# Kernel tuning notes

Measured on AMD Instinct MI355X. Metric: run time of the kernel, lower is better.

Reference implementation:

```python
import math
import jax, jax.numpy as jnp
from jax import lax
import numpy as np

D_MODEL = 1024
BATCH = 16
SEQ = 256
DEPTH = 4
DEC_BATCH = 2
DEC_SEQ = 1024
PAST_LEN = 512

GRID_W = 64
N_EVEN = (DEPTH + 1) // 2
N_ODD = DEPTH // 2
Q_BLOCK = 128
ROPE_THETA = 10000.0
NORM_EPS = 1e-6
DH = 64
A_W = D_MODEL // 2
CONV_K = 31
H_B = D_MODEL // (4 * DH)
B_W = H_B * 2 * DH
H_C = D_MODEL // (2 * DH)
KV_C = H_C // 4
G_C = H_C // KV_C
C_W = H_C * DH
H_D = D_MODEL // (2 * DH)
KV_D = H_D // 4
G_D = H_D // KV_D
D_W = H_D * DH
WINDOW = 128

IN_E = 3 * A_W + 4 * B_W
OUT_E = A_W + B_W
SPLIT_E = [A_W, 2 * A_W, 3 * A_W, 3 * A_W + B_W, 3 * A_W + 2 * B_W, 3 * A_W + 3 * B_W]
IN_O = 2 * C_W + 2 * KV_C * DH + 2 * D_W + 2 * KV_D * DH
OUT_O = C_W + D_W
_o = np.cumsum([C_W, KV_C * DH, KV_C * DH, C_W, D_W, KV_D * DH, KV_D * DH])
SPLIT_O = [int(v) for v in _o]


F32 = jnp.float32


def rms_norm(x, g):
    xf = x.astype(F32)
    y = xf * lax.rsqrt(jnp.mean(xf * xf, axis=-1, keepdims=True) + NORM_EPS)
    return (y * g.astype(F32)).astype(x.dtype)


def layer_norm(x, g, b):
    xf = x.astype(F32)
    mu = jnp.mean(xf, axis=-1, keepdims=True)
    var = jnp.mean(jnp.square(xf - mu), axis=-1, keepdims=True)
    y = (xf - mu) * lax.rsqrt(var + NORM_EPS) * g.astype(F32) + b.astype(F32)
    return y.astype(x.dtype)


def rope_2d(x):
    T, d = x.shape[1], x.shape[-1]
    rows = T // GRID_W
    nf = d // 4
    row = jnp.repeat(jnp.arange(rows), GRID_W).astype(F32)
    col = jnp.tile(jnp.arange(GRID_W), rows).astype(F32)
    inv = ROPE_THETA ** (-jnp.arange(nf, dtype=F32) / nf)
    ang = jnp.stack([row[:, None] * inv, col[:, None] * inv], axis=1)
    ang = ang.reshape((T,) + (1,) * (x.ndim - 3) + (2, nf))
    cos, sin = jnp.cos(ang), jnp.sin(ang)
    xr = x.astype(F32).reshape(x.shape[:-1] + (2, 2, nf))
    x1, x2 = xr[..., 0, :], xr[..., 1, :]
    out = jnp.stack([x1 * cos - x2 * sin, x2 * cos + x1 * sin], axis=-2)
    return out.reshape(x.shape).astype(x.dtype)


def over_query_blocks(fn, q):
    b, T = q.shape[:2]
    nb = T // Q_BLOCK
    qb = jnp.moveaxis(q.reshape((b, nb, Q_BLOCK) + q.shape[2:]), 1, 0)
    ob = lax.map(fn, qb)
    return jnp.moveaxis(ob, 0, 1).reshape((b, T) + ob.shape[3:])


def diff_attend(q, k, v, lam):
    s = jnp.einsum('bqhcd,bkhcd->bhcqk', q, k).astype(F32) * (q.shape[-1] ** -0.5)
    p = jax.nn.softmax(s, axis=-1)
    w = p[:, :, 0] - lam * p[:, :, 1]
    return jnp.einsum('bhqk,bkhv->bqhv', w.astype(v.dtype), v)


def gqa_attend(q, k, v, sink=None):
    s = jnp.einsum('bqngd,bknd->bngqk', q, k).astype(F32) * (q.shape[-1] ** -0.5)
    if sink is None:
        p = jax.nn.softmax(s, axis=-1)
    else:
        sk = jnp.broadcast_to(sink.astype(F32)[None, :, :, None, None], s.shape[:-1] + (1,))
        p = jax.nn.softmax(jnp.concatenate([s, sk], axis=-1), axis=-1)[..., :-1]
    return jnp.einsum('bngqk,bknd->bqngd', p.astype(v.dtype), v)


def banded_sink_attend(q, k, v, ck, cv, sink):
    b, T, N, G, d = q.shape
    nb = T // Q_BLOCK
    L = ck.shape[1]
    scale = d ** -0.5

    def band(a):
        ab = a.reshape(b, nb, Q_BLOCK, N, d)
        ap = jnp.pad(ab, ((0, 0), (1, 1), (0, 0), (0, 0), (0, 0)))
        return jnp.concatenate([ap[:, :-2], ap[:, 1:-1], ap[:, 2:]], axis=2)

    qb = jnp.moveaxis(q.reshape(b, nb, Q_BLOCK, N, G, d), 1, 0)
    kb = jnp.moveaxis(band(k), 1, 0)
    vb = jnp.moveaxis(band(v), 1, 0)
    blk = jnp.arange(nb)[:, None, None]
    qpos = blk * Q_BLOCK + jnp.arange(Q_BLOCK)[None, :, None]
    kpos = (blk - 1) * Q_BLOCK + jnp.arange(3 * Q_BLOCK)[None, None, :]
    valid = (jnp.abs(qpos - kpos) <= WINDOW) & (kpos >= 0) & (kpos < T)

    def one(args):
        qi, ki, vi, mi = args
        s_loc = jnp.einsum('bqngd,bknd->bngqk', qi, ki).astype(F32) * scale
        s_loc = jnp.where(mi[None, None, None], s_loc, -jnp.inf)
        s_ctx = jnp.einsum('bqngd,bknd->bngqk', qi, ck).astype(F32) * scale
        sk = jnp.broadcast_to(sink.astype(F32)[None, :, :, None, None], s_ctx.shape[:-1] + (1,))
        p = jax.nn.softmax(jnp.concatenate([s_ctx, s_loc, sk], axis=-1), axis=-1)
        p_ctx = p[..., :L].astype(v.dtype)
        p_loc = p[..., L:L + 3 * Q_BLOCK].astype(v.dtype)
        return (jnp.einsum('bngqk,bknd->bqngd', p_ctx, cv)
                + jnp.einsum('bngqk,bknd->bqngd', p_loc, vi))

    ob = lax.map(one, (qb, kb, vb, valid))
    return jnp.moveaxis(ob, 0, 1).reshape(b, T, N, G, d)


def even_mix(h, w_in, conv_w, conv_b, ln_g, ln_b, lam_vec, subln_g, w_out, lam_init, ctx_kv):
    b, T, _ = h.shape
    a_u, a_g, a_z, b_q, b_k, b_v, b_z = jnp.split(h @ w_in, SPLIT_E, axis=-1)
    a = a_u * jax.nn.sigmoid(a_g)
    a = lax.conv_general_dilated(a, conv_w[:, None, :].astype(a.dtype), window_strides=(1,),
                                 padding=[(CONV_K // 2, CONV_K // 2)],
                                 dimension_numbers=('NWC', 'WIO', 'NWC'),
                                 feature_group_count=A_W) + conv_b
    a = jax.nn.silu(layer_norm(a, ln_g, ln_b)) * jax.nn.silu(a_z)
    q = b_q.reshape(b, T, H_B, 2, DH)
    k = b_k.reshape(b, T, H_B, 2, DH)
    v = b_v.reshape(b, T, H_B, 2 * DH)
    lv = lam_vec.astype(F32)
    lam = jnp.exp(jnp.sum(lv[0] * lv[1])) - jnp.exp(jnp.sum(lv[2] * lv[3])) + lam_init
    if ctx_kv is None:
        keys, vals, new_kv = k, v, (k, v)
    else:
        q, k = rope_2d(q), rope_2d(k)
        keys = jnp.concatenate([ctx_kv[0], k], axis=1)
        vals = jnp.concatenate([ctx_kv[1], v], axis=1)
        new_kv = None
    o = over_query_blocks(lambda qb: diff_attend(qb, keys, vals, lam), q)
    o = rms_norm(o, subln_g) * (1.0 - lam_init)
    o = o.reshape(b, T, B_W) * jax.nn.silu(b_z)
    return jnp.concatenate([a, o], axis=-1) @ w_out, new_kv


def odd_mix(h, w_in, q_norm, k_norm, sink, w_out, ctx_kv):
    b, T, _ = h.shape
    c_q, c_k, c_v, c_z, d_q, d_k, d_v, d_z = jnp.split(h @ w_in, SPLIT_O, axis=-1)
    cq = rms_norm(c_q.reshape(b, T, KV_C, G_C, DH), q_norm)
    ck = rms_norm(c_k.reshape(b, T, KV_C, DH), k_norm)
    cv = c_v.reshape(b, T, KV_C, DH)
    dq = d_q.reshape(b, T, KV_D, G_D, DH)
    dk = d_k.reshape(b, T, KV_D, DH)
    dv = d_v.reshape(b, T, KV_D, DH)
    sk = sink.reshape(KV_D, G_D)
    if ctx_kv is None:
        oc = over_query_blocks(lambda qb: gqa_attend(qb, ck, cv), cq)
        od = over_query_blocks(lambda qb: gqa_attend(qb, dk, dv, sk), dq)
        new_kv = (ck, cv, dk, dv)
    else:
        cck, ccv, cdk, cdv = ctx_kv
        cq, ck, dq, dk = rope_2d(cq), rope_2d(ck), rope_2d(dq), rope_2d(dk)
        keys = jnp.concatenate([cck, ck], axis=1)
        vals = jnp.concatenate([ccv, cv], axis=1)
        oc = over_query_blocks(lambda qb: gqa_attend(qb, keys, vals), cq)
        od = banded_sink_attend(dq, dk, dv, cdk, cdv, sk)
        new_kv = None
    oc = oc.reshape(b, T, C_W) * jax.nn.silu(c_z)
    od = od.reshape(b, T, D_W) * jax.nn.silu(d_z)
    return jnp.concatenate([oc, od], axis=-1) @ w_out, new_kv


def modulation(cond, w_mod, b_mod):
    m = (jax.nn.silu(cond) @ w_mod + b_mod).reshape(-1, 1, 3 * D_MODEL)
    return jnp.split(m, 3, axis=-1)


def setup_inputs(seed: int = 0) -> dict:
    key = jax.random.key(seed)
    ks = iter(jax.random.split(key, 32))
    nrm = lambda shape, s=1.0: jax.random.normal(next(ks), shape, F32) * s
    return {
        'x_prompt': nrm((BATCH, SEQ, D_MODEL)),
        'x_sample': nrm((DEC_BATCH, DEC_SEQ, D_MODEL)),
        'cache_b_k': nrm((DEC_BATCH, N_EVEN, PAST_LEN, H_B, 2, DH)),
        'cache_b_v': nrm((DEC_BATCH, N_EVEN, PAST_LEN, H_B, 2 * DH)),
        'cache_c_k': nrm((DEC_BATCH, N_ODD, PAST_LEN, KV_C, DH)),
        'cache_c_v': nrm((DEC_BATCH, N_ODD, PAST_LEN, KV_C, DH)),
        'cache_d_k': nrm((DEC_BATCH, N_ODD, PAST_LEN, KV_D, DH)),
        'cache_d_v': nrm((DEC_BATCH, N_ODD, PAST_LEN, KV_D, DH)),
        'c': nrm((DEC_BATCH, D_MODEL)),
        'c_ctx': nrm((D_MODEL,)),
        'norm_pre': 1.0 + nrm((DEPTH, D_MODEL), 0.1),
        'norm_post': 1.0 + nrm((DEPTH, D_MODEL), 0.1),
        'w_mod': nrm((DEPTH, D_MODEL, 3 * D_MODEL), 0.5 * D_MODEL ** -0.5),
        'b_mod': nrm((DEPTH, 3 * D_MODEL), 0.02),
        'w_in_even': nrm((N_EVEN, D_MODEL, IN_E), D_MODEL ** -0.5),
        'a_conv_w': nrm((N_EVEN, CONV_K, A_W), CONV_K ** -0.5),
        'a_conv_b': nrm((N_EVEN, A_W), 0.02),
        'a_ln_g': 1.0 + nrm((N_EVEN, A_W), 0.1),
        'a_ln_b': nrm((N_EVEN, A_W), 0.02),
        'b_lambda': nrm((N_EVEN, 4, DH), 0.1),
        'b_subln_g': 1.0 + nrm((N_EVEN, 2 * DH), 0.1),
        'w_out_even': nrm((N_EVEN, OUT_E, D_MODEL), OUT_E ** -0.5),
        'w_in_odd': nrm((N_ODD, D_MODEL, IN_O), D_MODEL ** -0.5),
        'c_q_norm': 1.0 + nrm((N_ODD, DH), 0.1),
        'c_k_norm': 1.0 + nrm((N_ODD, DH), 0.1),
        'd_sink': nrm((N_ODD, H_D), 0.5),
        'w_out_odd': nrm((N_ODD, OUT_O, D_MODEL), OUT_O ** -0.5),
    }


def reference(x_prompt, x_sample, cache_b_k, cache_b_v, cache_c_k, cache_c_v, cache_d_k, cache_d_v,
              c, c_ctx, norm_pre, norm_post, w_mod, b_mod, w_in_even, a_conv_w, a_conv_b, a_ln_g,
              a_ln_b, b_lambda, b_subln_g, w_out_even, w_in_odd, c_q_norm, c_k_norm, d_sink,
              w_out_odd):
    xp, xs = x_prompt, x_sample
    nbk, nbv, nck, ncv, ndk, ndv = [], [], [], [], [], []
    for l in range(DEPTH):
        i = l // 2
        sh_p, sc_p, g_p = modulation(c_ctx, w_mod[l], b_mod[l])
        sh_s, sc_s, g_s = modulation(c, w_mod[l], b_mod[l])
        hp = rms_norm(xp, norm_pre[l]) * (1.0 + sc_p) + sh_p
        hs = rms_norm(xs, norm_pre[l]) * (1.0 + sc_s) + sh_s
        if l % 2 == 0:
            lam_init = 0.8 - 0.6 * math.exp(-0.3 * l)
            args = (w_in_even[i], a_conv_w[i], a_conv_b[i], a_ln_g[i], a_ln_b[i],
                    b_lambda[i], b_subln_g[i], w_out_even[i], lam_init)
            op, (kp, vp) = even_mix(hp, *args, None)
            os_, _ = even_mix(hs, *args, (cache_b_k[:, i], cache_b_v[:, i]))
            nbk.append(kp)
            nbv.append(vp)
        else:
            args = (w_in_odd[i], c_q_norm[i], c_k_norm[i], d_sink[i], w_out_odd[i])
            op, (ck, cv, dk, dv) = odd_mix(hp, *args, None)
            os_, _ = odd_mix(hs, *args, (cache_c_k[:, i], cache_c_v[:, i],
                                         cache_d_k[:, i], cache_d_v[:, i]))
            nck.append(ck)
            ncv.append(cv)
            ndk.append(dk)
            ndv.append(dv)
        xp = xp + g_p * rms_norm(op, norm_post[l])
        xs = xs + g_s * rms_norm(os_, norm_post[l])
    return (xp, xs, jnp.stack(nbk, axis=1), jnp.stack(nbv, axis=1), jnp.stack(nck, axis=1),
# ... rest of the reference not shown
```

## Files before the change

### kernel.hip

```cpp
#include <hip/hip_runtime.h>
#include <hip/hip_cooperative_groups.h>
#include <cstdio>
#include <cstdint>
namespace cg = cooperative_groups;

#define DI __device__ __forceinline__
typedef unsigned short bf16_t;
typedef short bf16x8 __attribute__((ext_vector_type(8)));
typedef short s16x4 __attribute__((ext_vector_type(4)));
typedef float f32x16 __attribute__((ext_vector_type(16)));
typedef float f32x4 __attribute__((ext_vector_type(4)));
typedef float f32x2 __attribute__((ext_vector_type(2)));
typedef unsigned u32x4 __attribute__((ext_vector_type(4)));
typedef unsigned u32x2 __attribute__((ext_vector_type(2)));
typedef __bf16 bf2_t __attribute__((ext_vector_type(2)));

DI unsigned pk2(float lo, float hi) { f32x2 v = {lo, hi}; return __builtin_bit_cast(unsigned, __builtin_convertvector(v, bf2_t)); }
DI float bf_lo(unsigned u) { return __uint_as_float(u << 16); }
DI float bf_hi(unsigned u) { return __uint_as_float(u & 0xffff0000u); }
DI f32x16 mfma32(bf16x8 a, bf16x8 b, f32x16 c) { return __builtin_amdgcn_mfma_f32_32x32x16_bf16(a, b, c, 0, 0, 0); }
DI float sigmoidf_(float x) { return __builtin_amdgcn_rcpf(1.0f + __expf(-x)); }
DI int opaque_tid() { int t = threadIdx.x; asm volatile("" : "+v"(t)); return t; }
template <int CTRL> DI float dpp_f(float v) { return __builtin_bit_cast(float, __builtin_amdgcn_update_dpp(0, __builtin_bit_cast(int, v), CTRL, 0xF, 0xF, true)); }
DI float wave_sum(float v) {
  v += dpp_f<0xB1>(v);
  v += dpp_f<0x4E>(v);
  v += dpp_f<0x141>(v);
  v += dpp_f<0x140>(v);
  v += __shfl_xor(v, 16);
  const auto sw = __builtin_amdgcn_permlane32_swap(__float_as_uint(v), __float_as_uint(v), false, false);
  return __uint_as_float(sw[0]) + __uint_as_float(sw[1]);
}

constexpr int NTOK = 6144, NP = 4096;
constexpr float EPS = 1e-6f;
constexpr size_t OFF_NBK = 6291456, OFF_NBV = 10485760, OFF_NCK = 14680064, OFF_NCV = 15728640, OFF_NDK = 16777216, OFF_NDV = 17825792;
constexpr size_t WS_CTR = 0;
constexpr size_t WS_BAR = 1024;
constexpr size_t WS_MOD = 16384;
constexpr size_t WS_WIE = WS_MOD + 147456;
constexpr size_t WS_WOE = WS_WIE + 14680064;
constexpr size_t WS_WIO = WS_WOE + 4194304;
constexpr size_t WS_WOO = WS_WIO + 10485760;
constexpr size_t WS_CBK = WS_WOO + 4194304;
constexpr size_t WS_CBV = WS_CBK + 2097152;
constexpr size_t WS_CCK = WS_CBV + 2097152;
constexpr size_t WS_CCV = WS_CCK + 524288;
constexpr size_t WS_CDK = WS_CCV + 524288;
constexpr size_t WS_CDV = WS_CDK + 524288;
constexpr size_t WS_H = WS_CDV + 524288;
constexpr size_t WS_QKV = WS_H + 12582912;
constexpr size_t WS_VT = WS_QKV + 37748736;
constexpr size_t WS_VTD = WS_VT + 1572864;
constexpr size_t WS_MIX = WS_VT + 6291456;
constexpr size_t WS_O = WS_MIX + 12582912;
constexpr size_t WS_END = WS_O + 25165824;

struct Params {
  const float* in[27];
  float* out;
  unsigned char* ws;
};

constexpr int NPHASE = 18;


#define XB_TMO      128
#define XB_XCNT(j)  (256  + 64 * (j))
#define XB_XSUB(j)  (1280 + 64 * (j))
#define XB_XGEN(j)  (2304 + 64 * (j))
#define XB_TOP      3328
#define XB_TOPGEN   3392
#define XCD_BAR_WORDS 3456
#define XB_SPIN_CAP (1u << 18)
#define LAS __attribute__((address_space(3)))
DI unsigned xb_ld(unsigned* p) { return __hip_atomic_load(p, __ATOMIC_RELAXED, __HIP_MEMORY_SCOPE_AGENT); }
DI unsigned xb_add(unsigned* p, unsigned v) { return __hip_atomic_fetch_add(p, v, __ATOMIC_RELAXED, __HIP_MEMORY_SCOPE_AGENT); }
DI unsigned xb_xcc_id() { return (unsigned)__builtin_amdgcn_s_getreg((3 << 11) | 20) & 0xFu; }
#define XB_SPIN(cond, bar) do { unsigned _sp = 0; while (cond) { __builtin_amdgcn_s_sleep(1); \
    if ((++_sp & 255u) == 0u) { if (xb_ld(&(bar)[XB_TMO])) break; if (_sp > XB_SPIN_CAP) { atomicAdd(&(bar)[XB_TMO], 1u); break; } } } } while (0)
struct XcdBarrier { unsigned* bar; unsigned x; volatile LAS unsigned* st; };
DI XcdBarrier xcd_barrier_post(unsigned* bar, volatile LAS unsigned* st) {
  XcdBarrier b; b.bar = bar; b.x = xb_xcc_id(); b.st = st;
  if (threadIdx.x == 0) (void)xb_add(&bar[XB_XCNT(b.x)], 1u);
  return b;
}
DI void xcd_barrier_complete(unsigned* bar, unsigned x, unsigned& nloc, unsigned& nx) {
  const unsigned G = gridDim.x * gridDim.y * gridDim.z;
  unsigned sum, cnt, mine, sp = 0u;
  for (;;) {
    sum = 0u; cnt = 0u; mine = 0u;
#pragma unroll
    for (unsigned j = 0; j < 16; ++j) { const unsigned c = xb_ld(&bar[XB_XCNT(j)]); sum += c; cnt += (c > 0u) ? 1u : 0u; mine = (j == x) ? c : mine; }
    if (sum == G) break;
    __builtin_amdgcn_s_sleep(1);
    if ((++sp & 255u) == 0u) { if (xb_ld(&bar[XB_TMO])) break; if (sp > XB_SPIN_CAP) { atomicAdd(&bar[XB_TMO], 1u); break; } }
  }
  nloc = mine > 0u ? mine : 1u; nx = cnt > 0u ? cnt : 1u;
}
DI void xcd_barrier(const XcdBarrier& b) {
  asm volatile("s_waitcnt vmcnt(0)" ::: "memory");
  __syncthreads();
  if (threadIdx.x == 0) {
    unsigned* bar = b.bar;
    __builtin_amdgcn_s_waitcnt(0);
    unsigned nloc = b.st[0], nx = b.st[1];
    if (nloc == 0u) { xcd_barrier_complete(bar, b.x, nloc, nx); b.st[0] = nloc; b.st[1] = nx; }
    const unsigned old = xb_add(&bar[XB_XSUB(b.x)], 1u);
    const unsigned gen = old / nloc;
    if (old + 1u == (gen + 1u) * nloc) {
      __builtin_amdgcn_fence(__ATOMIC_RELEASE, "agent");
      asm volatile("s_waitcnt vmcnt(0)" ::: "memory");
      const unsigned og = xb_add(&bar[XB_TOP], 1u);
      const unsigned tg = og / nx;
      if (og + 1u == (tg + 1u) * nx) xb_add(&bar[XB_TOPGEN], 1u);
      else XB_SPIN(xb_ld(&bar[XB_TOPGEN]) == tg, bar);
      __builtin_amdgcn_fence(__ATOMIC_ACQUIRE, "agent");
      xb_add(&bar[XB_XGEN(b.x)], 1u);
      asm volatile("s_waitcnt vmcnt(0)" ::: "memory");
    } else {
      XB_SPIN(xb_ld(&bar[XB_XGEN(b.x)]) == gen, bar);
      __builtin_amdgcn_fence(__ATOMIC_ACQUIRE, "agent");
      asm volatile("s_waitcnt vmcnt(0)" ::: "memory");
    }
  }
  __syncthreads();
}

template <bool PERMK>
DI void trans_tile(const float* __restrict__ src, int sstride, bf16_t* __restrict__ dst, int dstride, unsigned char* lds) {
  bf16_t* T = (bf16_t*)lds;
  const int tid = opaque_tid();
  __syncthreads();
#pragma unroll
  for (int ps = 0; ps < 4; ++ps) {
    const int ksrc = (tid >> 4) + 16 * ps, nn = (tid & 15) * 4;
    const int kk = PERMK ? ((ksrc & ~12) | ((ksrc & 4) << 1) | ((ksrc & 8) >> 1)) : ksrc;
    const f32x4 v = *(const f32x4*)(src + (size_t)ksrc * sstride + nn);
    const unsigned a = pk2(v[0], v[1]), b = pk2(v[2], v[3]);
    T[(nn + 0) * 66 + kk] = (bf16_t)(a & 0xffffu);
    T[(nn + 1) * 66 + kk] = (bf16_t)(a >> 16);
    T[(nn + 2) * 66 + kk] = (bf16_t)(b & 0xffffu);
    T[(nn + 3) * 66 + kk] = (bf16_t)(b >> 16);
  }
  __syncthreads();
  const int n = tid >> 2, ch = tid & 3;
  const unsigned* Tr = (const unsigned*)(T + n * 66 + ch * 16);
  u32x4 o0 = {Tr[0], Tr[1], Tr[2], Tr[3]}, o1 = {Tr[4], Tr[5], Tr[6], Tr[7]};
  u32x4* d = (u32x4*)(dst + (size_t)n * dstride + ch * 16);
  d[0] = o0; d[1] = o1;
}

DI void conv_tile4096(const float* __restrict__ src, bf16_t* __restrict__ dst) {
  const int tid = opaque_tid();
#pragma unroll
  for (int ps = 0; ps < 4; ++ps) {
    const int e = ps * 1024 + tid * 4;
    const f32x4 v = *(const f32x4*)(src + e);
    u32x2 o = {pk2(v[0], v[1]), pk2(v[2], v[3])};
    *(u32x2*)(dst + e) = o;
  }
}

DI void mod_tile(const Params& p, int t, unsigned char* lds) {
  const int l = t / 96, grp = t % 96;
  float* sc = (float*)lds;
  float* red = (float*)(lds + 12288);
  const int tid = opaque_tid();
  __syncthreads();
  for (int idx = tid; idx < 3072; idx += 256) {
    const int r = idx >> 10, k = idx & 1023;
    const float c = (r == 0) ? p.in[9][k] : p.in[8][(r - 1) * 1024 + k];
    sc[idx] = c / (1.0f + expf(-c));
  }
  __syncthreads();
  const int cg4 = tid & 7, kr = tid >> 3;
  const float* W = p.in[12] + (size_t)l * 1024 * 3072 + grp * 32 + cg4 * 4;
  f32x4 a0 = {0, 0, 0, 0}, a1 = {0, 0, 0, 0}, a2 = {0, 0, 0, 0};
#pragma unroll 8
  for (int ps = 0; ps < 32; ++ps) {
    const int k = kr + 32 * ps;
    const f32x4 wv = *(const f32x4*)(W + (size_t)k * 3072);
    a0 += sc[k] * wv; a1 += sc[1024 + k] * wv; a2 += sc[2048 + k] * wv;
  }
  float* rp = red + (kr * 8 + cg4) * 12;
  *(f32x4*)(rp) = a0; *(f32x4*)(rp + 4) = a1; *(f32x4*)(rp + 8) = a2;
  __syncthreads();
  if (tid < 96) {
    const int r = tid >> 5, c = tid & 31;
    float s = 0.f;
    for (int k2 = 0; k2 < 32; ++k2) s += red[(k2 * 8 + (c >> 2)) * 12 + r * 4 + (c & 3)];
    float* mod = (float*)(p.ws + WS_MOD);
    mod[(l * 3 + r) * 3072 + grp * 32 + c] = s + p.in[13][l * 3072 + grp * 32 + c];
  }
}

DI void wdesc(const Params& p, int u, const float*& src, int& ss, bf16_t*& dst) {
  if (u < 1792) {
    const int i = u / 896, v = u % 896, kt = v & 15, dt = v >> 4;
    const int sb = dt < 16 ? ((dt & 1) ? 8 + (dt >> 1) : (dt >> 1)) : dt;
    src = p.in[14] + (size_t)i * 1024 * 3584 + (size_t)kt * 64 * 3584 + sb * 64; ss = 3584;
    dst = (bf16_t*)(p.ws + WS_WIE) + (size_t)i * 3584 * 1024 + (size_t)dt * 64 * 1024 + kt * 64;
  } else if (u < 2304) {
    u -= 1792; const int i = u >> 8, v = u & 255, kt = v & 15, dt = v >> 4;
    src = p.in[21] + (size_t)i * 1024 * 1024 + (size_t)kt * 64 * 1024 + dt * 64; ss = 1024;
    dst = (bf16_t*)(p.ws + WS_WOE) + (size_t)i * 1024 * 1024 + (size_t)dt * 64 * 1024 + kt * 64;
  } else if (u < 3584) {
    u -= 2304; const int i = u / 640, v = u % 640, kt = v & 15, dt = v >> 4;
    src = p.in[22] + (size_t)i * 1024 * 2560 + (size_t)kt * 64 * 2560 + dt * 64; ss = 2560;
    dst = (bf16_t*)(p.ws + WS_WIO) + (size_t)i * 2560 * 1024 + (size_t)dt * 64 * 1024 + kt * 64;
  } else {
    u -= 3584; const int i = u >> 8, v = u & 255, kt = v & 15, dt = v >> 4;
    src = p.in[26] + (size_t)i * 1024 * 1024 + (size_t)kt * 64 * 1024 + dt * 64; ss = 1024;
    dst = (bf16_t*)(p.ws + WS_WOO) + (size_t)i * 1024 * 1024 + (size_t)dt * 64 * 1024 + kt * 64;
  }
}
DI void phase_prep(const Params& p, unsigned char* lds) {
  const int tid = opaque_tid();
  for (int t = blockIdx.x; t < 384; t += gridDim.x) mod_tile(p, t, lds);
  {
    bf16_t* T = (bf16_t*)lds;
    f32x4 cur[4], nxt[4];
    const float* src; int ss; bf16_t* dst;
    int u = blockIdx.x;
    if (u < 4096) {
      wdesc(p, u, src, ss, dst);
#pragma unroll
      for (int ps = 0; ps < 4; ++ps) cur[ps] = *(const f32x4*)(src + (size_t)((tid >> 4) + 16 * ps) * ss + (tid & 15) * 4);
    }
    while (u < 4096) {
      const int un = u + gridDim.x;
      bf16_t* dcur = dst;
      if (un < 4096) {
        wdesc(p, un, src, ss, dst);
#pragma unroll
        for (int ps = 0; ps < 4; ++ps) nxt[ps] = *(const f32x4*)(src + (size_t)((tid >> 4) + 16 * ps) * ss + (tid & 15) * 4);
      }
      __builtin_amdgcn_sched_barrier(0);
      __syncthreads();
#pragma unroll
      for (int ps = 0; ps < 4; ++ps) {
        const int kk = (tid >> 4) + 16 * ps, nn = (tid & 15) * 4;
        const unsigned a = pk2(cur[ps][0], cur[ps][1]), b2 = pk2(cur[ps][2], cur[ps][3]);
        T[(nn + 0) * 66 + kk] = (bf16_t)(a & 0xffffu);
        T[(nn + 1) * 66 + kk] = (bf16_t)(a >> 16);
        T[(nn + 2) * 66 + kk] = (bf16_t)(b2 & 0xffffu);
        T[(nn + 3) * 66 + kk] = (bf16_t)(b2 >> 16);
      }
      __syncthreads();
      {
        const int n = tid >> 2, ch = tid & 3;
        const unsigned* Tr = (const unsigned*)(T + n * 66 + ch * 16);
        u32x4 o0 = {Tr[0], Tr[1], Tr[2], Tr[3]}, o1 = {Tr[4], Tr[5], Tr[6], Tr[7]};
        u32x4* d = (u32x4*)(dcur + (size_t)n * 1024 + ch * 16);
        d[0] = o0; d[1] = o1;
      }
#pragma unroll
      for (int ps = 0; ps < 4; ++ps) cur[ps] = nxt[ps];
      u = un;
    }
  }
  for (int t = 4480 + blockIdx.x; t < 5248; t += gridDim.x) {
    if (t < 4864) {
      int u = t - 4480;
      if (u < 256) {
        const int bi = u >> 6, v = u & 63, kt = v & 7, ct = v >> 3;
        trans_tile<true>(p.in[3] + ((size_t)bi * 512 + kt * 64) * 512 + ct * 64, 512,
                   (bf16_t*)(p.ws + WS_CBV) + ((size_t)bi * 512 + ct * 64) * 512 + kt * 64, 512, lds);
      } else {
        const bool isd = u >= 320; u -= isd ? 320 : 256;
        const int bi = u >> 4, v = u & 15, kt = v & 7, ct = v >> 3;
        trans_tile<true>(p.in[isd ? 7 : 5] + ((size_t)bi * 512 + kt * 64) * 128 + ct * 64, 128,
                   (bf16_t*)(p.ws + (isd ? WS_CDV : WS_CCV)) + ((size_t)bi * 128 + ct * 64) * 512 + kt * 64, 512, lds);
      }
    } else {
      int u = t - 4864;
      if (u < 256) conv_tile4096(p.in[2] + (size_t)u * 4096, (bf16_t*)(p.ws + WS_CBK) + (size_t)u * 4096);
      else if (u < 320) conv_tile4096(p.in[4] + (size_t)(u - 256) * 4096, (bf16_t*)(p.ws + WS_CCK) + (size_t)(u - 256) * 4096);
      else conv_tile4096(p.in[6] + (size_t)(u - 320) * 4096, (bf16_t*)(p.ws + WS_CDK) + (size_t)(u - 320) * 4096);
    }
  }
}

DI void phase_post(const Params& p, int ldone, int lnext) {
  const int tid = opaque_tid(); const int lane = tid & 63, w = tid >> 6;
  const float* mod = (const float*)(p.ws + WS_MOD);
  const bf16_t* O = (const bf16_t*)(p.ws + WS_O);
  bf16_t* H = (bf16_t*)(p.ws + WS_H);
  for (int row = blockIdx.x * 4 + w; row < NTOK; row += gridDim.x * 4) {
    const int r = row < NP ? 0 : 1 + ((row - NP) >> 10);
    const float* xin = (ldone <= 0) ? (row < NP ? p.in[0] + (size_t)row * 1024 : p.in[1] + (size_t)(row - NP) * 1024) : p.out + (size_t)row * 1024;
    f32x4 x[4], gv[4], nv[4], shv[4], scv[4], npv[4]; u32x2 ov[4];
#pragma unroll
    for (int j = 0; j < 4; ++j) x[j] = *(const f32x4*)(xin + lane * 4 + 256 * j);
    if (ldone >= 0) {
      const float* g = mod + (size_t)(ldone * 3 + r) * 3072 + 2048;
      const float* np_ = p.in[11] + ldone * 1024;
#pragma unroll
      for (int j = 0; j < 4; ++j) { ov[j] = *(const u32x2*)(O + (size_t)row * 1024 + lane * 4 + 256 * j); gv[j] = *(const f32x4*)(g + lane * 4 + 256 * j); nv[j] = *(const f32x4*)(np_ + lane * 4 + 256 * j); }
    }
    if (lnext < 4) {
      const float* sh = mod + (size_t)(lnext * 3 + r) * 3072;
      const float* npre = p.in[10] + lnext * 1024;
#pragma unroll
      for (int j = 0; j < 4; ++j) { const int c = lane * 4 + 256 * j; shv[j] = *(const f32x4*)(sh + c); scv[j] = *(const f32x4*)(sh + 1024 + c); npv[j] = *(const f32x4*)(npre + c); }
    }
    __builtin_amdgcn_sched_barrier(0);
    if (ldone >= 0) {
      f32x4 o[4]; float ss = 0.f;
#pragma unroll
      for (int j = 0; j < 4; ++j) { o[j] = (f32x4){bf_lo(ov[j][0]), bf_hi(ov[j][0]), bf_lo(ov[j][1]), bf_hi(ov[j][1])}; ss += o[j][0] * o[j][0] + o[j][1] * o[j][1] + o[j][2] * o[j][2] + o[j][3] * o[j][3]; }
      ss = wave_sum(ss);
      const float rs = rsqrtf(ss * (1.0f / 1024.0f) + EPS);
#pragma unroll
      for (int j = 0; j < 4; ++j) {
        x[j] = x[j] + gv[j] * (o[j] * rs * nv[j]);
        *(f32x4*)(p.out + (size_t)row * 1024 + lane * 4 + 256 * j) = x[j];
      }
    }
    if (lnext < 4) {
      float ss = 0.f;
#pragma unroll
      for (int j = 0; j < 4; ++j) ss += x[j][0] * x[j][0] + x[j][1] * x[j][1] + x[j][2] * x[j][2] + x[j][3] * x[j][3];
      ss = wave_sum(ss);
      const float rs = rsqrtf(ss * (1.0f / 1024.0f) + EPS);
#pragma unroll
      for (int j = 0; j < 4; ++j) {
        const int c = lane * 4 + 256 * j;
        const f32x4 hv = x[j] * rs * npv[j] * (1.0f + scv[j]) + shv[j];
        u32x2 o2 = {pk2(hv[0], hv[1]), pk2(hv[2], hv[3])};
        *(u32x2*)(H + (size_t)row * 1024 + c) = o2;
      }
    }
  }
}

DI void gemm_core(const bf16_t* __restrict__ A, const bf16_t* __restrict__ B, int K, f32x16 (&acc)[2][2], unsigned char* lds) {
  const int tid = opaque_tid(), lane = tid & 63, w = tid >> 6, wr = w >> 1, wc = w & 1, r31 = lane & 31, hh = lane >> 5;
  u32x4 ra[4], rb[4];
#pragma unroll
  for (int mi = 0; mi < 2; ++mi)
#pragma unroll
    for (int ni = 0; ni < 2; ++ni)
#pragma unroll
      for (int i = 0; i < 16; ++i) acc[mi][ni][i] = 0.f;
  __syncthreads();
#pragma unroll
  for (int i = 0; i < 4; ++i) {
    const int c = tid + 256 * i, row = c >> 3, ch = c & 7;
    ra[i] = *(const u32x4*)(A + (size_t)row * K + ch * 8);
    rb[i] = *(const u32x4*)(B + (size_t)row * K + ch * 8);
  }
#pragma unroll
  for (int i = 0; i < 4; ++i) {
    const int c = tid + 256 * i, row = c >> 3, ch = c & 7, off = row * 128 + ((ch ^ ((row >> 1) & 7)) << 4);
    *(u32x4*)(lds + off) = ra[i]; *(u32x4*)(lds + 16384 + off) = rb[i];
  }
  __syncthreads();
  const int nk = K >> 6;
  for (int kt = 0; kt < nk; ++kt) {
    if (kt + 1 < nk) {
#pragma unroll
      for (int i = 0; i < 4; ++i) {
        const int c = tid + 256 * i, row = c >> 3, ch = c & 7;
        ra[i] = *(const u32x4*)(A + (size_t)row * K + (kt + 1) * 64 + ch * 8);
        rb[i] = *(const u32x4*)(B + (size_t)row * K + (kt + 1) * 64 + ch * 8);
      }
    }
    __builtin_amdgcn_sched_barrier(0);
    const unsigned char* sa = lds + (kt & 1) * 32768 + (wr * 64 + r31) * 128;
    const unsigned char* sb = lds + (kt & 1) * 32768 + 16384 + (wc * 64 + r31) * 128;
    const int sx = (r31 >> 1) & 7;
    bf16x8 af[2][2], bfr[2][2];
#pragma unroll
    for (int mi = 0; mi < 2; ++mi) af[0][mi] = *(const bf16x8*)(sa + mi * 4096 + ((hh ^ sx) << 4));
#pragma unroll
    for (int ni = 0; ni < 2; ++ni) bfr[0][ni] = *(const bf16x8*)(sb + ni * 4096 + ((hh ^ sx) << 4));
#pragma unroll
    for (int ks = 0; ks < 4; ++ks) {
      if (ks < 3) {
        const int sw = (((ks + 1) * 2 + hh) ^ sx) << 4;
#pragma unroll
        for (int mi = 0; mi < 2; ++mi) af[(ks + 1) & 1][mi] = *(const bf16x8*)(sa + mi * 4096 + sw);
#pragma unroll
        for (int ni = 0; ni < 2; ++ni) bfr[(ks + 1) & 1][ni] = *(const bf16x8*)(sb + ni * 4096 + sw);
      }
      __builtin_amdgcn_sched_barrier(0);
#pragma unroll
      for (int mi = 0; mi < 2; ++mi)
// ... 98 lines not shown
          const float* g = gnorm + (cc & 1) * 32;
#pragma unroll
          for (int j = 0; j < 32; ++j) v[j] *= rs * g[j];
        }
        if (f32out) {
          const int b = tok >> 8, s = tok & 255;
          float* o = f32out + ((size_t)b * 512 + s) * W + cc * 32;
#pragma unroll
          for (int j = 0; j < 8; ++j) *(f32x4*)(o + j * 4) = (f32x4){v[j * 4], v[j * 4 + 1], v[j * 4 + 2], v[j * 4 + 3]};
        }
        if (type == 0) {
          if (do_rope) {
            const int s = (tok - NP) & 1023;
            const float pos = (float)((cc & 1) ? (s & 63) : (s >> 6));
#pragma unroll
            for (int f = 0; f < 16; ++f) {
              const float ang = pos * INVF[f];
              const float sn = __sinf(ang), cs = __cosf(ang);
              const float x1 = v[f], x2 = v[16 + f];
              v[f] = x1 * cs - x2 * sn; v[16 + f] = x2 * cs + x1 * sn;
            }
          }
          if (do_silu) {
#pragma unroll
            for (int j = 0; j < 32; ++j) v[j] = v[j] * sigmoidf_(v[j]);
          }
          u32x4* d = (u32x4*)(qkv + (size_t)tok * qstride + outcol + cc * 32);
#pragma unroll
          for (int j = 0; j < 4; ++j) d[j] = (u32x4){pk2(v[j * 8], v[j * 8 + 1]), pk2(v[j * 8 + 2], v[j * 8 + 3]), pk2(v[j * 8 + 4], v[j * 8 + 5]), pk2(v[j * 8 + 6], v[j * 8 + 7])};
        }
      }
      if (type == 2) {
        const int c = tid & 127, rg = tid >> 7;
        unsigned o[16];
#pragma unroll
        for (int j = 0; j < 16; ++j) o[j] = pk2(stage[(rg * 32 + 2 * j) * 132 + c], stage[(rg * 32 + 2 * j + 1) * 132 + c]);
        const int t0 = tokbase + rg * 32;
        size_t idx;
        if (!samp) { const int b = t0 >> 8, s0 = t0 & 255; idx = ((size_t)b * ncv + vcol0 + c) * 256 + s0; }
        else { const int ts = t0 - NP, b = ts >> 10, s0 = ts & 1023; idx = (size_t)NP * ncv + ((size_t)b * ncv + vcol0 + c) * 1024 + s0; }
        u32x4* d = (u32x4*)(vtbase + idx);
#pragma unroll
        for (int j = 0; j < 4; ++j) {
          const int q0 = 4 * j;
          d[j] = (u32x4){o[(q0 & ~6) | ((q0 & 2) << 1) | ((q0 & 4) >> 1)], o[((q0 + 1) & ~6) | (((q0 + 1) & 2) << 1) | (((q0 + 1) & 4) >> 1)],
                         o[((q0 + 2) & ~6) | (((q0 + 2) & 2) << 1) | (((q0 + 2) & 4) >> 1)], o[((q0 + 3) & ~6) | (((q0 + 3) & 2) << 1) | (((q0 + 3) & 4) >> 1)]};
        }
      }
    }
  }
}

DI void gemm_out_tile(const Params& p, int l, int tile, unsigned char* lds) {
  const int tid = opaque_tid(), lane = tid & 63, w = tid >> 6, wr = w >> 1, wc = w & 1, r31 = lane & 31, hh = lane >> 5;
  const bool odd = l & 1; const int li = l >> 1;
  const int mt = tile >> 3, nt = tile & 7;
  const bf16_t* A = (const bf16_t*)(p.ws + WS_MIX) + (size_t)mt * 128 * 1024;
  const bf16_t* B = (const bf16_t*)(p.ws + (odd ? WS_WOO : WS_WOE)) + (size_t)li * 1024 * 1024 + (size_t)nt * 128 * 1024;
  f32x16 acc[2][2];
  gemm_core(A, B, 1024, acc, lds);
  float* stage = (float*)lds;
  bf16_t* O = (bf16_t*)(p.ws + WS_O);
#pragma unroll 1
  for (int half = 0; half < 2; ++half) {
    __syncthreads();
    if (wr == half) {
#pragma unroll
      for (int mi = 0; mi < 2; ++mi)
#pragma unroll
        for (int ni = 0; ni < 2; ++ni)
#pragma unroll
          for (int i = 0; i < 16; ++i)
            stage[(mi * 32 + (i & 3) + 8 * (i >> 2) + 4 * hh) * 132 + wc * 64 + ni * 32 + r31] = acc[mi][ni][i];
    }
    __syncthreads();
    const int row = tid >> 2, cc = tid & 3;
    float v[32];
#pragma unroll
    for (int j = 0; j < 8; ++j) {
      const f32x4 a = *(const f32x4*)(stage + row * 132 + cc * 32 + j * 4);
#pragma unroll
      for (int e = 0; e < 4; ++e) v[j * 4 + e] = a[e];
    }
    u32x4* d = (u32x4*)(O + (size_t)(mt * 128 + half * 64 + row) * 1024 + nt * 128 + cc * 32);
#pragma unroll
    for (int j = 0; j < 4; ++j) d[j] = (u32x4){pk2(v[j * 8], v[j * 8 + 1]), pk2(v[j * 8 + 2], v[j * 8 + 3]), pk2(v[j * 8 + 4], v[j * 8 + 5]), pk2(v[j * 8 + 6], v[j * 8 + 7])};
  }
}

template <int MODE, int KS>
DI void attn_task(const Params& p, int l, int kind, int b, int head, int qt, int sub, int rotn, int rotd, unsigned char* lds) {
  constexpr int NKC = MODE == 0 ? 2 : 1;
  constexpr int DV = MODE == 0 ? 128 : 64;
  constexpr int NT = DV / 32;
  constexpr int NKT = KS ? 1 : 2;
  constexpr int NG = KS ? 2 : 4;
  constexpr int KCH = NKC * 2;
  constexpr int VCH = DV / 32;
  constexpr int VOFF = NKC * 8192;
  constexpr int STAGE = VOFF + DV * 128;
  constexpr float SC = 0.18033688011112042f;
  constexpr float DEFER_RAW = 8.0f / SC;
  const int tid = opaque_tid(), lane = tid & 63, w = tid >> 6, r31 = lane & 31, hh = lane >> 5;
  const int kh = KS ? (w & 1) : 0;
  const int hq = (MODE == 1) ? (KS ? head * 4 + sub * 2 + (w >> 1) : head * 4 + w) : 0;
  const int li = l >> 1;
  const bf16_t* qkv = (const bf16_t*)(p.ws + WS_QKV);
  bf16_t* mix = (bf16_t*)(p.ws + WS_MIX);
  bool samp, isD = false; int q0, tok0, T;
  const bf16_t *k0p = nullptr, *k1p, *v0p = nullptr, *v1p; int ks0 = 0, ks1, vs0 = 0, vs1;
  int nt0 = 0, t1lo = 0, t1hi; bool windowed = false, has_sink = false; float sinkv = 0.f;
  if (MODE == 0) {
    samp = (kind == 0);
    q0 = qt * (KS ? 32 : 64);
    if (samp) { tok0 = NP + b * 1024; T = 1024; } else { tok0 = b * 256; T = 256; }
    k1p = qkv + (size_t)tok0 * 3072 + 1536 + head * 128; ks1 = 3072;
    const bf16_t* vt = (const bf16_t*)(p.ws + WS_VT);
    v1p = vt + (samp ? (size_t)NP * 512 + ((size_t)b * 512 + head * 128) * 1024 : ((size_t)b * 512 + head * 128) * 256); vs1 = T;
    t1hi = T >> 6;
    if (samp) {
      nt0 = 8;
      k0p = (const bf16_t*)(p.ws + WS_CBK) + ((size_t)(b * 2 + li) * 512) * 512 + head * 128; ks0 = 512;
      v0p = (const bf16_t*)(p.ws + WS_CBV) + ((size_t)(b * 2 + li) * 512 + head * 128) * 512; vs0 = 512;
    }
  } else {
    isD = kind & 1; samp = kind < 2;
    q0 = qt * 32;
    if (samp) { tok0 = NP + b * 1024; T = 1024; } else { tok0 = b * 256; T = 256; }
    k1p = qkv + (size_t)tok0 * 2560 + (isD ? 1792 : 512) + head * 64; ks1 = 2560;
    const bf16_t* vt = (const bf16_t*)(p.ws + (isD ? WS_VTD : WS_VT));
    v1p = vt + (samp ? (size_t)NP * 128 + ((size_t)b * 128 + head * 64) * 1024 : ((size_t)b * 128 + head * 64) * 256); vs1 = T;
    t1hi = T >> 6;
    if (samp) {
      nt0 = 8;
      k0p = (const bf16_t*)(p.ws + (isD ? WS_CDK : WS_CCK)) + ((size_t)(b * 2 + li) * 512) * 128 + head * 64; ks0 = 128;
      v0p = (const bf16_t*)(p.ws + (isD ? WS_CDV : WS_CCV)) + ((size_t)(b * 2 + li) * 128 + head * 64) * 512; vs0 = 512;
    }
    if (isD) {
      has_sink = true; sinkv = p.in[25][li * 8 + hq];
      if (samp) { windowed = true; const int lo = q0 - 128, hi = q0 + 159; t1lo = (lo < 0 ? 0 : lo) >> 6; t1hi = ((hi > 1023 ? 1023 : hi) >> 6) + 1; }
    }
  }
  const int qrow = (MODE == 0 && !KS) ? q0 + 32 * (w & 1) + r31 : q0 + r31;
  const bf16_t* qp = (MODE == 0) ? qkv + (size_t)(tok0 + qrow) * 3072 + 1024 + head * 128 + (w >> 1) * 64
                                 : qkv + (size_t)(tok0 + qrow) * 2560 + (isD ? 1280 : 0) + hq * 64;
  bf16x8 qf[4];
#pragma unroll
  for (int ks = 0; ks < 4; ++ks) qf[ks] = *(const bf16x8*)(qp + ks * 16 + hh * 8);
  const int koff = (MODE == 0) ? (w >> 1) * 8192 : 0;
  const int nst = nt0 + (t1hi - t1lo);
  const int rot = (rotn * nst) / rotd;
  const int swz = (r31 >> 1) & 7;

  typedef __attribute__((address_space(3))) unsigned lds_u32_t;
  typedef __attribute__((address_space(1))) const unsigned glb_u32_t;
  auto dma = [&](int i, int buf) {
    int st = i + rot; if (st >= nst) st -= nst;
    const bf16_t* kp; int kst; const bf16_t* vp; int vst; int key0;
    if (st < nt0) { kp = k0p; kst = ks0; vp = v0p; vst = vs0; key0 = st * 64; }
    else { kp = k1p; kst = ks1; vp = v1p; vst = vs1; key0 = (t1lo + st - nt0) * 64; }
    unsigned char* base = lds + buf * STAGE;
#pragma unroll
    for (int j = 0; j < KCH; ++j) {
      const int q = tid + 256 * j, sb = q >> 9, within = q & 511, row = within >> 3, ch = (within & 7) ^ ((row >> 1) & 7);
      __builtin_amdgcn_global_load_lds((glb_u32_t*)(kp + (size_t)(key0 + row) * kst + sb * 64 + ch * 8), (lds_u32_t*)(base + q * 16), 16, 0, 0);
    }
#pragma unroll
    for (int j = 0; j < VCH; ++j) {
      const int q = tid + 256 * j, dv = q >> 3, ch = (q & 7) ^ ((dv >> 1) & 7);
      __builtin_amdgcn_global_load_lds((glb_u32_t*)(vp + (size_t)dv * vst + key0 + ch * 8), (lds_u32_t*)(base + VOFF + q * 16), 16, 0, 0);
    }
  };

  f32x16 O[NT];
#pragma unroll
  for (int t = 0; t < NT; ++t)
#pragma unroll
    for (int i = 0; i < 16; ++i) O[t][i] = 0.f;
  float m = has_sink ? sinkv * 8.0f : -1e30f;
  float lsum = (has_sink && hh == 0 && kh == 0) ? 1.0f : 0.f;

  __syncthreads();
  dma(0, 0);
  asm volatile("s_waitcnt vmcnt(0)" ::: "memory");
  __syncthreads();
  for (int it = 0; it < nst; ++it) {
    if (it + 1 < nst) dma(it + 1, (it + 1) & 1);
    __builtin_amdgcn_sched_barrier(0);
    const unsigned char* ksub = lds + (it & 1) * STAGE + koff;
    const unsigned char* vsub = lds + (it & 1) * STAGE + VOFF;
    f32x16 s[NKT];
    {
      bf16x8 kf[NKT][4];
#pragma unroll
      for (int ks = 0; ks < 4; ++ks)
#pragma unroll
        for (int kt = 0; kt < NKT; ++kt) kf[kt][ks] = *(const bf16x8*)(ksub + ((KS ? kh : kt) * 32 + r31) * 128 + (((ks * 2 + hh) ^ swz) << 4));
      __builtin_amdgcn_sched_barrier(0);
      __builtin_amdgcn_s_setprio(1);
#pragma unroll
      for (int kt = 0; kt < NKT; ++kt)
#pragma unroll
        for (int i = 0; i < 16; ++i) s[kt][i] = 0.f;
#pragma unroll
      for (int ks = 0; ks < 4; ++ks)
#pragma unroll
        for (int kt = 0; kt < NKT; ++kt) s[kt] = mfma32(kf[kt][ks], qf[ks], s[kt]);
      __builtin_amdgcn_s_setprio(0);
    }
    bf16x8 vf[2][NT];
#pragma unroll
    for (int t = 0; t < NT; ++t) vf[0][t] = *(const bf16x8*)(vsub + (t * 32 + r31) * 128 + (((kh * 4 + hh) ^ swz) << 4));
    if (MODE == 1 && windowed) {
      int st = it + rot; if (st >= nst) st -= nst;
      if (st >= nt0) {
        const int key0 = (t1lo + st - nt0) * 64, qpos = q0 + r31;
#pragma unroll
        for (int kt = 0; kt < NKT; ++kt)
#pragma unroll
          for (int i = 0; i < 16; ++i) {
            const int kpos = key0 + (KS ? kh : kt) * 32 + (i & 3) + 8 * (i >> 2) + 4 * hh;
            const int d = qpos - kpos;
            if (d > 128 || d < -128) s[kt][i] = -1e30f;
          }
      }
    }
    float mx = s[0][0];
#pragma unroll
    for (int kt = 0; kt < NKT; ++kt)
#pragma unroll
      for (int i = 0; i < 16; ++i) mx = fmaxf(mx, s[kt][i]);
    { const auto sw = __builtin_amdgcn_permlane32_swap(__float_as_uint(mx), __float_as_uint(mx), false, false);
      mx = fmaxf(__uint_as_float(sw[0]), __uint_as_float(sw[1])); }
    if (__any(mx > m + DEFER_RAW)) {
      const float mnew = fmaxf(m, mx);
      const float alpha = __builtin_amdgcn_exp2f((m - mnew) * SC);
      m = mnew;
      lsum *= alpha;
#pragma unroll
      for (int t = 0; t < NT; ++t)
#pragma unroll
        for (int i = 0; i < 16; ++i) O[t][i] *= alpha;
    }
    const float mc = m * SC;
    f32x2 ps2 = {0.f, 0.f};
#pragma unroll
    for (int kt = 0; kt < NKT; ++kt)
#pragma unroll
      for (int i = 0; i < 16; i += 2) {
        const f32x2 sv = {s[kt][i], s[kt][i + 1]};
        const f32x2 tv = sv * SC - mc;
        f32x2 ev; ev.x = __builtin_amdgcn_exp2f(tv.x); ev.y = __builtin_amdgcn_exp2f(tv.y);
        s[kt][i] = ev.x; s[kt][i + 1] = ev.y;
        ps2 += ev;
      }
    lsum += ps2.x + ps2.y;
#pragma unroll
    for (int g = 0; g < NG; ++g) {
      const int kt = KS ? 0 : (g >> 1), sx = g & 1;
      if (g < NG - 1) {
#pragma unroll
        for (int t = 0; t < NT; ++t) vf[(g + 1) & 1][t] = *(const bf16x8*)(vsub + (t * 32 + r31) * 128 + ((((kh * 2 + g + 1) * 2 + hh) ^ swz) << 4));
      }
      __builtin_amdgcn_sched_barrier(0);
      u32x4 pw = {pk2(s[kt][8 * sx + 0], s[kt][8 * sx + 1]), pk2(s[kt][8 * sx + 2], s[kt][8 * sx + 3]),
                  pk2(s[kt][8 * sx + 4], s[kt][8 * sx + 5]), pk2(s[kt][8 * sx + 6], s[kt][8 * sx + 7])};
      const bf16x8 pf = __builtin_bit_cast(bf16x8, pw);
#pragma unroll
      for (int t = 0; t < NT; ++t) O[t] = mfma32(vf[g & 1][t], pf, O[t]);
      __builtin_amdgcn_sched_barrier(0);
    }
    asm volatile("s_waitcnt vmcnt(0)" ::: "memory");
    __syncthreads();
  }
  float* X = (float*)lds;
  if (KS) {
    constexpr int RS = NT * 16 + 2;
    const int pi = w >> 1;
    if (kh == 1) {
#pragma unroll
      for (int t = 0; t < NT; ++t)
#pragma unroll
        for (int i = 0; i < 16; ++i) X[((pi * RS + t * 16 + i) << 6) + lane] = O[t][i];
      X[((pi * RS + NT * 16) << 6) + lane] = m;
      X[((pi * RS + NT * 16 + 1) << 6) + lane] = lsum;
    }
    __syncthreads();
    if (kh == 0) {
      const float m1 = X[((pi * RS + NT * 16) << 6) + lane], l1 = X[((pi * RS + NT * 16 + 1) << 6) + lane];
      const float mm = fmaxf(m, m1);
      const float a0 = __builtin_amdgcn_exp2f((m - mm) * SC), a1 = __builtin_amdgcn_exp2f((m1 - mm) * SC);
#pragma unroll
      for (int t = 0; t < NT; ++t)
#pragma unroll
        for (int i = 0; i < 16; ++i) O[t][i] = O[t][i] * a0 + X[((pi * RS + t * 16 + i) << 6) + lane] * a1;
      lsum = lsum * a0 + l1 * a1;
    }
    __syncthreads();
  }
  const float ltot = lsum + __shfl_xor(lsum, 32);
  const float inv = 1.0f / ltot;
  const int tok = tok0 + qrow;
  if (MODE == 1) {
    if (kh == 0) {
      const bf16_t* zp = qkv + (size_t)tok * 2560 + (isD ? 2048 : 768) + hq * 64;
      bf16_t* op = mix + (size_t)tok * 1024 + (isD ? 512 : 0) + hq * 64;
#pragma unroll
      for (int t = 0; t < NT; ++t)
#pragma unroll
        for (int i4 = 0; i4 < 4; ++i4) {
          const int dv0 = t * 32 + 8 * i4 + 4 * hh;
          const u32x2 z = *(const u32x2*)(zp + dv0);
          u32x2 o = {pk2(O[t][4 * i4] * inv * bf_lo(z[0]), O[t][4 * i4 + 1] * inv * bf_hi(z[0])),
                     pk2(O[t][4 * i4 + 2] * inv * bf_lo(z[1]), O[t][4 * i4 + 3] * inv * bf_hi(z[1]))};
          *(u32x2*)(op + dv0) = o;
        }
    }
  } else {
    const float* lv = p.in[19] + li * 256;
    float d1 = wave_sum(lv[lane] * lv[64 + lane]), d2 = wave_sum(lv[128 + lane] * lv[192 + lane]);
    const float lam_init = (l == 0) ? 0.2f : 0.47071301834358416f;
    const float lam = expf(d1) - expf(d2) + lam_init;
    const int xr = KS ? 0 : (w & 1) * 64;
    if (w >= 2 && kh == 0) {
#pragma unroll
      for (int t = 0; t < NT; ++t)
#pragma unroll
        for (int i = 0; i < 16; ++i) X[((xr + t * 16 + i) << 6) + lane] = O[t][i] * inv;
    }
    __syncthreads();
    if (w < 2 && kh == 0) {
      float ss = 0.f;
#pragma unroll
      for (int t = 0; t < NT; ++t)
#pragma unroll
        for (int i = 0; i < 16; ++i) { const float o = O[t][i] * inv - lam * X[((xr + t * 16 + i) << 6) + lane]; O[t][i] = o; ss += o * o; }
      ss += __shfl_xor(ss, 32);
      const float scale = rsqrtf(ss * (1.0f / 128.0f) + EPS) * (1.0f - lam_init);
      const float* sg = p.in[20] + li * 128;
      const bf16_t* zp = qkv + (size_t)tok * 3072 + 2560 + head * 128;
      bf16_t* op = mix + (size_t)tok * 1024 + 512 + head * 128;
#pragma unroll
      for (int t = 0; t < NT; ++t)
#pragma unroll
        for (int i4 = 0; i4 < 4; ++i4) {
          const int dv0 = t * 32 + 8 * i4 + 4 * hh;
          const u32x2 z = *(const u32x2*)(zp + dv0);
          const f32x4 g = *(const f32x4*)(sg + dv0);
          u32x2 o = {pk2(O[t][4 * i4] * scale * g[0] * bf_lo(z[0]), O[t][4 * i4 + 1] * scale * g[1] * bf_hi(z[0])),
                     pk2(O[t][4 * i4 + 2] * scale * g[2] * bf_lo(z[1]), O[t][4 * i4 + 3] * scale * g[3] * bf_hi(z[1]))};
          *(u32x2*)(op + dv0) = o;
        }
    }
  }
}

DI void conv_task(const Params& p, int l, int tile, unsigned char* lds) {
  const int tid = opaque_tid(), lane = tid & 63, w = tid >> 6;
  const int li = l >> 1;
  const bf16_t* qkv = (const bf16_t*)(p.ws + WS_QKV);
  bf16_t* mix = (bf16_t*)(p.ws + WS_MIX);
  const int t0 = tile * 32;
  const int seq_lo = t0 < NP ? (t0 & ~255) : NP + ((t0 - NP) & ~1023);
  const int seq_hi = seq_lo + (t0 < NP ? 256 : 1024);
  __syncthreads();
  {
    u32x4 v[16];
#pragma unroll
    for (int i = 0; i < 16; ++i) {
      const int c = tid + 256 * i, rr = c >> 6, ch = c & 63, tk = t0 - 15 + rr;
      v[i] = (u32x4){0u, 0u, 0u, 0u};
      if (c < 62 * 64 && tk >= seq_lo && tk < seq_hi) v[i] = *(const u32x4*)(qkv + (size_t)tk * 3072 + ch * 8);
    }
#pragma unroll
    for (int i = 0; i < 16; ++i) {
      const int c = tid + 256 * i, rr = c >> 6, ch = c & 63;
      if (c < 62 * 64) *(u32x4*)(lds + rr * 1024 + ch * 16) = v[i];
    }
  }
  __syncthreads();
  const float* cw = p.in[15] + (size_t)li * 31 * 512;
  const float* cb = p.in[16] + li * 512;
  const float* lg = p.in[17] + li * 512;
  const float* lb = p.in[18] + li * 512;
  float sum[8], sq[8];
#pragma unroll
  for (int tt = 0; tt < 8; ++tt) { sum[tt] = 0.f; sq[tt] = 0.f; }
#pragma unroll 1
  for (int pz = 0; pz < 4; ++pz) {
    const int ch = pz * 128 + lane * 2;
    f32x2 wv[31];
#pragma unroll
    for (int j = 0; j < 31; ++j) wv[j] = *(const f32x2*)(cw + j * 512 + ch);
    const f32x2 bias = *(const f32x2*)(cb + ch);
    float r[8][2];
#pragma unroll
    for (int tt = 0; tt < 8; ++tt) { r[tt][0] = bias[0]; r[tt][1] = bias[1]; }
#pragma unroll
    for (int rr = 0; rr < 38; ++rr) {
      const unsigned xv = *(const unsigned*)(lds + (w * 8 + rr) * 1024 + ch * 2);
      const float x0 = bf_lo(xv), x1 = bf_hi(xv);
#pragma unroll
      for (int tt = 0; tt < 8; ++tt) {
        const int j = rr - tt;
        if (j >= 0 && j < 31) { r[tt][0] += wv[j][0] * x0; r[tt][1] += wv[j][1] * x1; }
      }
    }
#pragma unroll
    for (int tt = 0; tt < 8; ++tt) {
      sum[tt] += r[tt][0] + r[tt][1]; sq[tt] += r[tt][0] * r[tt][0] + r[tt][1] * r[tt][1];
      *(unsigned*)(mix + (size_t)(t0 + w * 8 + tt) * 1024 + ch) = pk2(r[tt][0], r[tt][1]);
    }
  }
#pragma unroll
  for (int tt = 0; tt < 8; ++tt) {
    const float mu = wave_sum(sum[tt]) * (1.0f / 512.0f);
    const float var = wave_sum(sq[tt]) * (1.0f / 512.0f) - mu * mu;
    sum[tt] = mu; sq[tt] = rsqrtf(fmaxf(var, 0.f) + EPS);
  }
#pragma unroll 1
  for (int pz = 0; pz < 4; ++pz) {
    const int ch = pz * 128 + lane * 2;
    const f32x2 g = *(const f32x2*)(lg + ch), bb = *(const f32x2*)(lb + ch);
    unsigned rv[8], zv[8];
#pragma unroll
// ... 88 lines not shown
```

Measured before the change: 735.6 us.

## Stage attention K/V tiles through registers with two-deep prefetch; nontemporal weight loads

The attention K/V staging no longer uses direct global-to-LDS DMA. Tiles are now loaded into registers two iterations ahead and written to the swizzled LDS double buffer one iteration ahead, which removes the per-iteration vmcnt(0) wait so global latency can overlap compute. Separately, the weight-conversion and modulation prep loads become nontemporal to avoid polluting cache with streamed fp32 weights. The register staging raises VGPR pressure and adds LDS store instructions, which may reduce occupancy.

```diff
diff --git a/kernel.hip b/kernel.hip
--- a/kernel.hip
+++ b/kernel.hip
@@ -136,7 +136,7 @@
   for (int ps = 0; ps < 4; ++ps) {
     const int ksrc = (tid >> 4) + 16 * ps, nn = (tid & 15) * 4;
     const int kk = PERMK ? ((ksrc & ~12) | ((ksrc & 4) << 1) | ((ksrc & 8) >> 1)) : ksrc;
-    const f32x4 v = *(const f32x4*)(src + (size_t)ksrc * sstride + nn);
+    const f32x4 v = __builtin_nontemporal_load((const f32x4*)(src + (size_t)ksrc * sstride + nn));
     const unsigned a = pk2(v[0], v[1]), b = pk2(v[2], v[3]);
     T[(nn + 0) * 66 + kk] = (bf16_t)(a & 0xffffu);
     T[(nn + 1) * 66 + kk] = (bf16_t)(a >> 16);
@@ -156,7 +156,7 @@
 #pragma unroll
   for (int ps = 0; ps < 4; ++ps) {
     const int e = ps * 1024 + tid * 4;
-    const f32x4 v = *(const f32x4*)(src + e);
+    const f32x4 v = __builtin_nontemporal_load((const f32x4*)(src + e));
     u32x2 o = {pk2(v[0], v[1]), pk2(v[2], v[3])};
     *(u32x2*)(dst + e) = o;
   }
@@ -180,7 +180,7 @@
 #pragma unroll 8
   for (int ps = 0; ps < 32; ++ps) {
     const int k = kr + 32 * ps;
-    const f32x4 wv = *(const f32x4*)(W + (size_t)k * 3072);
+    const f32x4 wv = __builtin_nontemporal_load((const f32x4*)(W + (size_t)k * 3072));
     a0 += sc[k] * wv; a1 += sc[1024 + k] * wv; a2 += sc[2048 + k] * wv;
   }
   float* rp = red + (kr * 8 + cg4) * 12;
@@ -226,7 +226,7 @@
     if (u < 4096) {
       wdesc(p, u, src, ss, dst);
 #pragma unroll
-      for (int ps = 0; ps < 4; ++ps) cur[ps] = *(const f32x4*)(src + (size_t)((tid >> 4) + 16 * ps) * ss + (tid & 15) * 4);
+      for (int ps = 0; ps < 4; ++ps) cur[ps] = __builtin_nontemporal_load((const f32x4*)(src + (size_t)((tid >> 4) + 16 * ps) * ss + (tid & 15) * 4));
     }
     while (u < 4096) {
       const int un = u + gridDim.x;
@@ -234,7 +234,7 @@
       if (un < 4096) {
         wdesc(p, un, src, ss, dst);
 #pragma unroll
-        for (int ps = 0; ps < 4; ++ps) nxt[ps] = *(const f32x4*)(src + (size_t)((tid >> 4) + 16 * ps) * ss + (tid & 15) * 4);
+        for (int ps = 0; ps < 4; ++ps) nxt[ps] = __builtin_nontemporal_load((const f32x4*)(src + (size_t)((tid >> 4) + 16 * ps) * ss + (tid & 15) * 4));
       }
       __builtin_amdgcn_sched_barrier(0);
       __syncthreads();
@@ -639,23 +639,37 @@
   const int rot = (rotn * nst) / rotd;
   const int swz = (r31 >> 1) & 7;
 
-  typedef __attribute__((address_space(3))) unsigned lds_u32_t;
-  typedef __attribute__((address_space(1))) const unsigned glb_u32_t;
-  auto dma = [&](int i, int buf) {
+  u32x4 rk[KCH], rv[VCH];
+  auto gload = [&](int i) {
     int st = i + rot; if (st >= nst) st -= nst;
     const bf16_t* kp; int kst; const bf16_t* vp; int vst; int key0;
     if (st < nt0) { kp = k0p; kst = ks0; vp = v0p; vst = vs0; key0 = st * 64; }
     else { kp = k1p; kst = ks1; vp = v1p; vst = vs1; key0 = (t1lo + st - nt0) * 64; }
+#pragma unroll
+    for (int j = 0; j < KCH; ++j) {
+      const int c = tid + 256 * j;
+      const int key = (NKC == 2) ? (c >> 4) : (c >> 3), cc = (NKC == 2) ? (c & 15) : (c & 7);
+      rk[j] = *(const u32x4*)(kp + (size_t)(key0 + key) * kst + cc * 8);
+    }
+#pragma unroll
+    for (int j = 0; j < VCH; ++j) {
+      const int c = tid + 256 * j, dv = c >> 3, ch = c & 7;
+      rv[j] = *(const u32x4*)(vp + (size_t)dv * vst + key0 + ch * 8);
+    }
+  };
+  auto lstore = [&](int buf) {
     unsigned char* base = lds + buf * STAGE;
 #pragma unroll
     for (int j = 0; j < KCH; ++j) {
-      const int q = tid + 256 * j, sb = q >> 9, within = q & 511, row = within >> 3, ch = (within & 7) ^ ((row >> 1) & 7);
-      __builtin_amdgcn_global_load_lds((glb_u32_t*)(kp + (size_t)(key0 + row) * kst + sb * 64 + ch * 8), (lds_u32_t*)(base + q * 16), 16, 0, 0);
+      const int c = tid + 256 * j;
+      const int key = (NKC == 2) ? (c >> 4) : (c >> 3), cc = (NKC == 2) ? (c & 15) : (c & 7);
+      const int sub = cc >> 3, ch = cc & 7;
+      *(u32x4*)(base + sub * 8192 + key * 128 + ((ch ^ ((key >> 1) & 7)) << 4)) = rk[j];
     }
 #pragma unroll
     for (int j = 0; j < VCH; ++j) {
-      const int q = tid + 256 * j, dv = q >> 3, ch = (q & 7) ^ ((dv >> 1) & 7);
-      __builtin_amdgcn_global_load_lds((glb_u32_t*)(vp + (size_t)dv * vst + key0 + ch * 8), (lds_u32_t*)(base + VOFF + q * 16), 16, 0, 0);
+      const int c = tid + 256 * j, dv = c >> 3, ch = c & 7;
+      *(u32x4*)(base + VOFF + dv * 128 + ((ch ^ ((dv >> 1) & 7)) << 4)) = rv[j];
     }
   };
 
@@ -668,11 +682,12 @@
   float lsum = (has_sink && hh == 0 && kh == 0) ? 1.0f : 0.f;
 
   __syncthreads();
-  dma(0, 0);
-  asm volatile("s_waitcnt vmcnt(0)" ::: "memory");
+  gload(0); lstore(0);
+  if (nst > 1) gload(1);
   __syncthreads();
   for (int it = 0; it < nst; ++it) {
-    if (it + 1 < nst) dma(it + 1, (it + 1) & 1);
+    if (it + 1 < nst) lstore((it + 1) & 1);
+    if (it + 2 < nst) gload(it + 2);
     __builtin_amdgcn_sched_barrier(0);
     const unsigned char* ksub = lds + (it & 1) * STAGE + koff;
     const unsigned char* vsub = lds + (it & 1) * STAGE + VOFF;
@@ -757,7 +772,6 @@
       for (int t = 0; t < NT; ++t) O[t] = mfma32(vf[g & 1][t], pf, O[t]);
       __builtin_amdgcn_sched_barrier(0);
     }
-    asm volatile("s_waitcnt vmcnt(0)" ::: "memory");
     __syncthreads();
   }
   float* X = (float*)lds;
```

Result: faster. 711.8 us (-3.2%).
